# Kernel optimization log

Measured on AMD Instinct MI355X. Metric: run time of the kernel, lower is better.

The kernel has to match this reference:

```python
"""Hybrid streaming-encoder residual block (Griffin-style parallel gated branches).

Per layer:
  mixer sub-layer : adaLN-modulated RMSNorm -> ONE combined input projection whose
                    columns feed (A) multi-scale retention (chunkwise recurrent, xPos/rotary
                    q/k, per-head RMS group norm, swish output gate) and (B) forgetting
                    attention (FoX, data-dependent cumulative log-forget bias, no positional
                    encoding), plus two per-channel sigmoid branch gates. Each branch is
                    projected to D_MODEL, the branches are merged by their gates, then ONE
                    output projection, adaLN gate, residual add.
  channel sub-layer: adaLN-modulated RMSNorm -> SwiGLU FFN -> adaLN gate -> residual add.
Final RMSNorm.

Inputs:  x (BATCH, SEQ, D_MODEL) f32, c (BATCH, D_MODEL) f32, per-layer weights stacked on DEPTH.
Output:  (BATCH, SEQ, D_MODEL).
Causality: retention is chunk-causal (full within a CHUNK, decay gamma^|t-s|); FoX is
per-frame causal (s <= t); FFN is pointwise.
"""
import math
import jax, jax.numpy as jnp
from jax import lax
import numpy as np

D_MODEL = 1024
BATCH = 2
SEQ = 8192
DEPTH = 1

CHUNK = 64
Q_BLOCK = 128
RET_HEADS = 4
RET_DK = 128
RET_DV = 256
RET_QK = RET_HEADS * RET_DK
RET_V = RET_HEADS * RET_DV
FOX_HEADS = 8
FOX_DH = 128
FOX_W = FOX_HEADS * FOX_DH
D_FF = (((8 * D_MODEL + 2) // 3 + 255) // 256) * 256
ROPE_THETA = 10000.0
EPS = 1e-6
SPLIT = (RET_QK, RET_QK, RET_V, RET_V, FOX_W, FOX_W, FOX_W, FOX_HEADS, D_MODEL, D_MODEL)
D_IN = 2 * RET_QK + 2 * RET_V + 3 * FOX_W + FOX_HEADS + 2 * D_MODEL


def rms_norm(x, w):
    xf = x.astype(jnp.float32)
    y = xf * lax.rsqrt(jnp.mean(xf * xf, axis=-1, keepdims=True) + EPS)
    return (y * w.astype(jnp.float32)).astype(x.dtype)


def modulate(h, shift, scale):
    return h * (1.0 + scale[:, None, :]) + shift[:, None, :]


def rotary(x, pos):
    half = x.shape[-1] // 2
    freqs = ROPE_THETA ** (-jnp.arange(half, dtype=jnp.float32) / half)
    ang = pos.astype(jnp.float32)[:, None] * freqs[None, :]
    cos = jnp.cos(ang)[None, :, None, :]
    sin = jnp.sin(ang)[None, :, None, :]
    xf = x.astype(jnp.float32)
    x1, x2 = xf[..., :half], xf[..., half:]
    return jnp.concatenate([x1 * cos - x2 * sin, x1 * sin + x2 * cos], axis=-1).astype(x.dtype)


def retention(q, k, v):
    """Chunkwise-recurrent multi-scale retention, chunk-causal.
    q,k (B,S,H,dk), v (B,S,H,dv) -> (B,S,H,dv) float32.
    Weight of key s for query t: gamma_h^|t-s| if chunk(s) <= chunk(t) else 0."""
    B, S, H, dk = q.shape
    dv = v.shape[-1]
    N = S // CHUNK
    log_gamma = jnp.log(1.0 - jnp.exp2(-5.0 - jnp.arange(H, dtype=jnp.float32)))
    qc = q.astype(jnp.float32).reshape(B, N, CHUNK, H, dk)
    kc = k.astype(jnp.float32).reshape(B, N, CHUNK, H, dk)
    vc = v.astype(jnp.float32).reshape(B, N, CHUNK, H, dv)
    idx = jnp.arange(CHUNK, dtype=jnp.float32)
    d_intra = jnp.exp(log_gamma[:, None, None] * jnp.abs(idx[:, None] - idx[None, :]))
    scores = jnp.einsum('bnihd,bnjhd->bnhij', qc, kc) * d_intra
    intra = jnp.einsum('bnhij,bnjhe->bnihe', scores, vc)
    k_dec = jnp.exp(log_gamma[None, :] * (CHUNK - idx)[:, None])
    summ = jnp.einsum('bnjhd,bnjhe->bnhde', kc * k_dec[None, None, :, :, None], vc)
    chunk_decay = jnp.exp(log_gamma * CHUNK)[None, :, None, None]

    def step(state, a):
        return chunk_decay * state + a, state

    _, s_in = lax.scan(step, jnp.zeros((B, H, dk, dv), jnp.float32), jnp.moveaxis(summ, 1, 0))
    s_in = jnp.moveaxis(s_in, 0, 1)
    q_dec = jnp.exp(log_gamma[None, :] * idx[:, None])
    inter = jnp.einsum('bnihd,bnhde->bnihe', qc * q_dec[None, None, :, :, None], s_in)
    return (intra + inter).reshape(B, S, H, dv)


def forgetting_attention(q, k, v, log_f):
    """FoX softmax attention: logit[t,s] = q_t.k_s/sqrt(d) + sum_{s<j<=t} log f_j, s <= t.
    q,k,v (B,S,H,d), log_f (B,S,H) float32 -> (B,S,H*d)."""
    B, S, H, d = q.shape
    nq = S // Q_BLOCK
    scale = 1.0 / math.sqrt(d)
    F = jnp.cumsum(log_f, axis=1).transpose(0, 2, 1)
    kt = k.transpose(0, 2, 1, 3)
    vt = v.transpose(0, 2, 1, 3)
    qb = jnp.moveaxis(q.transpose(0, 2, 1, 3).reshape(B, H, nq, Q_BLOCK, d), 2, 0)
    Fqb = jnp.moveaxis(F.reshape(B, H, nq, Q_BLOCK), 2, 0)
    kpos = jnp.arange(S)
    posb = kpos.reshape(nq, Q_BLOCK)

    def block(args):
        qi, fi, pi = args
        s = jnp.einsum('bhqd,bhkd->bhqk', qi, kt).astype(jnp.float32) * scale
        s = s + fi[..., :, None] - F[:, :, None, :]
        s = jnp.where((pi[:, None] >= kpos[None, :])[None, None], s, -jnp.inf)
        p = jax.nn.softmax(s, axis=-1)
        return jnp.einsum('bhqk,bhkd->bhqd', p.astype(vt.dtype), vt)

    out = lax.map(block, (qb, Fqb, posb))
    out = jnp.moveaxis(out, 0, 2).reshape(B, H, S, d).transpose(0, 2, 1, 3)
    return out.reshape(B, S, H * d)


def setup_inputs(seed: int = 0) -> dict:
    key = jax.random.key(seed)
    ks = jax.random.split(key, 16)
    f32 = jnp.float32
    L, D = DEPTH, D_MODEL
    nrm = lambda k, shape, fan: jax.random.normal(k, shape, f32) * (fan ** -0.5)
    return {
        "x": jax.random.normal(ks[0], (BATCH, SEQ, D), f32),
        "c": jax.random.normal(ks[1], (BATCH, D), f32),
        "ada_w": nrm(ks[2], (L, D, 6 * D), D) * 0.5,
        "ada_b": 0.01 * jax.random.normal(ks[3], (L, 6 * D), f32),
        "norm1_w": 1.0 + 0.01 * jax.random.normal(ks[4], (L, D), f32),
        "w_in": nrm(ks[5], (L, D, D_IN), D),
        "b_f": 1.0 + 3.0 * jax.random.uniform(ks[6], (L, FOX_HEADS), f32),
        "ret_proj": nrm(ks[7], (L, RET_V, D), RET_V),
        "fox_proj": nrm(ks[8], (L, FOX_W, D), FOX_W),
        "w_out": nrm(ks[9], (L, D, D), D),
        "norm2_w": 1.0 + 0.01 * jax.random.normal(ks[10], (L, D), f32),
        "w_gate": nrm(ks[11], (L, D, D_FF), D),
        "w_up": nrm(ks[12], (L, D, D_FF), D),
        "w_down": nrm(ks[13], (L, D_FF, D), D_FF),
        "norm_f_w": 1.0 + 0.01 * jax.random.normal(ks[14], (D,), f32),
    }


def reference(x, c, ada_w, ada_b, norm1_w, w_in, b_f, ret_proj, fox_proj, w_out,
              norm2_w, w_gate, w_up, w_down, norm_f_w):
    B, S, D = x.shape
    pos = jnp.arange(S)
    offs = [int(o) for o in np.cumsum(SPLIT)[:-1]]
    c_act = jax.nn.silu(c)
    for l in range(DEPTH):
        mod = c_act @ ada_w[l] + ada_b[l]
        sh1, sc1, g1, sh2, sc2, g2 = jnp.split(mod, 6, axis=-1)

        h = modulate(rms_norm(x, norm1_w[l]), sh1, sc1)
        z = h @ w_in[l]
        rq, rk, rv, rg, fq, fk, fv, ff, gr, gf = jnp.split(z, offs, axis=-1)

        rq = rotary(rq.reshape(B, S, RET_HEADS, RET_DK), pos)
        rk = rotary(rk.reshape(B, S, RET_HEADS, RET_DK), pos) * (RET_DK ** -0.5)
        ro = retention(rq, rk, rv.reshape(B, S, RET_HEADS, RET_DV))
        ro = ro * lax.rsqrt(jnp.mean(ro * ro, axis=-1, keepdims=True) + EPS)
        y_ret = (jax.nn.silu(rg.astype(jnp.float32)) * ro.reshape(B, S, RET_V)).astype(x.dtype)

        log_f = jax.nn.log_sigmoid((ff + b_f[l]).astype(jnp.float32))
        y_fox = forgetting_attention(fq.reshape(B, S, FOX_HEADS, FOX_DH),
                                     fk.reshape(B, S, FOX_HEADS, FOX_DH),
                                     fv.reshape(B, S, FOX_HEADS, FOX_DH), log_f)

        merged = jax.nn.sigmoid(gr) * (y_ret @ ret_proj[l]) + jax.nn.sigmoid(gf) * (y_fox @ fox_proj[l])
        x = x + g1[:, None, :] * (merged @ w_out[l])

        h2 = modulate(rms_norm(x, norm2_w[l]), sh2, sc2)
        ffn = (jax.nn.silu(h2 @ w_gate[l]) * (h2 @ w_up[l])) @ w_down[l]
        x = x + g2[:, None, :] * ffn
    return rms_norm(x, norm_f_w)
```

## Files before the change

### kernel.hip

```cpp
#include <hip/hip_runtime.h>
#include <hip/hip_cooperative_groups.h>
#include <hip/hip_bf16.h>
#include <cstdio>
#include <cstdint>
namespace cg = cooperative_groups;
#ifndef PROBE_A
#define PROBE_A 0
#endif
#ifndef PROBE_G
#define PROBE_G 0
#endif
#ifndef PROBE_R
#define PROBE_R 0
#endif
#ifndef PROBE_T
#define PROBE_T 0
#endif
#ifndef PROBE_D
#define PROBE_D 0
#endif
#ifndef PROBE_S
#define PROBE_S 0
#endif
#ifndef PROBE_F
// ... 439 lines not shown
}
__device__ __forceinline__ void block(const BlockRef& cur, const BlockRef& nxt, char* lds, Seam& S) {
    int tid = threadIdx.x; asm volatile("" : "+v"(tid)); const int wid = __builtin_amdgcn_readfirstlane(tid >> 6), lane = tid & 63, r32 = lane & 31, hi = lane >> 5;
    const int NT = (cur.P0 + QB) / KVBLK;
    const int qlo = cur.P0 + wid * QBLK, qm = qlo + r32 - 4 * hi;
    char* V_lds = lds; char* K_lds = lds + 2 * SHM_V; char* G_lds = lds + LDS_G;
    float* ws = (float*)(lds + 2 * SHM_V + 2 * SHM_K) + wid * 64; float* li_l = ws, * al_l = ws + 32;
    float m_reg = -1e30f, l_reg = 0; f32x16 o[4] = {};
    const int sr = tid >> 4, sc = (tid & 15) * 8, vst0 = v_st(sr, sc), vst1 = v_st(32 + sr, sc), kws = KSWZ(sr, sc * 2);
    const unsigned loff = (unsigned)(sr * KVP + sc) * 2u, goff = (unsigned)sr * 4u, qoff = (unsigned)(r32 * QP + hi * 8) * 2u;
    const int vb0 = (int)(uintptr_t)V_lds + v_rd_base(lane);
    const bf16_t* Kh = cur.K; const bf16_t* Vh = cur.V; const float* Gh = cur.G;
    const float gq = Gh[cur.P0];
#define RESC(a) do { if (__any((a) < 1.f)) { if (hi == 0) al_l[r32] = (a); asm volatile("s_waitcnt lgkmcnt(0)" ::: "memory");              \
                     for (int d_ = 0; d_ < 4; ++d_) for (int r = 0; r < 16; ++r) o[d_][r] *= al_l[crow(r, hi)]; } } while (0)
#define KBASE(t) ((t) * KVBLK)
#define MASKT(P0_, P1_, t) do { const int kb_ = KBASE(t); if (kb_ + KVBLK - 1 > qlo) mask_tile(P0_, P1_, qm - kb_); } while (0)
    constexpr int NQL = 8;
#define SEAM_K0() do { VMWN(NQL); SWRITE_HK(0); SBAR(); } while (0)
    f32x16 pA0, pA1, pB0, pB1; float mnA, mnB, alA, alB; bf16x8 pa0, pa1, pa2, pa3;
    SWRITE_HV(0); SBAR();
    if (NT > 1) { SLOAD_H(Kh, Vh, Gh, gq, KBASE(1)); }
    SBAR(); qkt<0>(pA0, pA1, K_lds, G_lds, r32, hi, S.qr);
    MASKT(pA0, pA1, 0); partialSM(pA0, pA1, m_reg, mnA, alA);
    if (NT > 1) { VMW(); SWRITE_H(1); }
    __syncthreads();
#define HALF_STEP(PX0, PX1, mnX, alX, PY0, PY1, alY, t, KB, VB, SB) do {                                                      \
        SBAR(); qkt<KB>(PX0, PX1, K_lds, G_lds, r32, hi, S.qr);                                             \
        finishSM(PY0, PY1, alY, l_reg, pa0, pa1, pa2, pa3); SBAR();                                                           \
        if ((t) + 1 < NT) { SLOAD_H(Kh, Vh, Gh, gq, KBASE((t) + 1)); SBAR(); }                                               \
        pv_tile<VB>(o, vb0, pa0, pa1, pa2, pa3); MASKT(PX0, PX1, (t)); partialSM(PX0, PX1, m_reg, mnX, alX);                                        \
        __syncthreads();                                                                                                      \
        if ((t) + 1 < NT) { VMW(); SWRITE_H(SB); }                                                                          \
        RESC(alX); __syncthreads(); } while (0)
    for (int t = 1; t + 1 < NT; t += 2) {
        HALF_STEP(pB0, pB1, mnB, alB, pA0, pA1, alA, t, 1, 0, 0);
        HALF_STEP(pA0, pA1, mnA, alA, pB0, pB1, alB, t + 1, 0, 1, 1);
    }
    { SBAR(); qkt<1>(pB0, pB1, K_lds, G_lds, r32, hi, S.qr); SBAR(); }
    SLOAD_H(nxt.K, nxt.V, nxt.G, nxt.G[nxt.P0], 0); SBAR();
    { const bf16_t* qb_ = nxt.Q + (size_t)(wid * QBLK) * QP;
#pragma unroll
    for (int d0 = 0; d0 < 8; ++d0) S.qr[d0] = ldu(qb_ + d0 * 16, qoff); }
    SBAR();
    finishSM(pA0, pA1, alA, l_reg, pa0, pa1, pa2, pa3); SBAR();
    pv_tile<0>(o, vb0, pa0, pa1, pa2, pa3);
    { MASKT(pB0, pB1, NT - 1); partialSM(pB0, pB1, m_reg, mnB, alB); __syncthreads(); RESC(alB);
      finishSM(pB0, pB1, alB, l_reg, pa0, pa1, pa2, pa3); SBAR(); pv_tile<1>(o, vb0, pa0, pa1, pa2, pa3); }
    SBAR(); SEAM_K0();
    if (hi == 0) li_l[r32] = l_reg; asm volatile("s_waitcnt lgkmcnt(0)" ::: "memory");
    float rli[16];
#pragma unroll
    for (int r = 0; r < 16; ++r) rli[r] = __builtin_amdgcn_rcpf(li_l[crow(r, hi)]);
    bf16_t* Ow = cur.O + (size_t)(wid * QBLK) * QP;
    unsigned ooff = (unsigned)(4 * hi * QP + r32) * 2u; asm volatile("" : "+v"(ooff));
#pragma unroll
    for (int r = 0; r < 16; ++r) { char* orp = (char*)(Ow + (size_t)((r & 3) + 8 * (r >> 2)) * QP);
#pragma unroll
        for (int d0 = 0; d0 < 4; ++d0) { const float v = o[d0][r] * rli[r];
            const float vn = __shfl_xor(v, 1);
            if ((r32 & 1) == 0) *(unsigned*)(orp + ooff + d0 * 64) = cvtpk_a(v, vn); } }
    __syncthreads();
#undef RESC
#undef KBASE
#undef MASKT
#undef SEAM_K0
#undef HALF_STEP
}
#undef ROW
#undef VMW
#undef VMWN
#undef SLOAD_H
#undef SWRITE_HK
#undef SWRITE_HV
#undef SWRITE_H
#undef KSWZ
#undef SBAR
}

namespace ret {
constexpr int PQ = 272, PT = 144, PO = 528;
constexpr int L_Q = 0, L_K = 64 * PQ, L_KT = L_K + 64 * PQ, L_VT = L_KT + 128 * PT, L_P = L_VT + 256 * PT, L_O = L_P + 64 * PT, L_END = L_O + 64 * PO;
static_assert(L_END <= 140000, "retention LDS");
__device__ __forceinline__ int crow(int r, int hi) { return (r & 3) + 8 * (r >> 2) + 4 * hi; }
#define MF32(a, b, c) __builtin_amdgcn_mfma_f32_32x32x16_bf16((a), (b), (c), 0, 0, 0)
__device__ __forceinline__ bf16x8 ld16(const LAS unsigned char* p) { return *(const LAS bf16x8*)p; }
template <bool PH2, bool DRY = false>
__device__ __forceinline__ void unit(int bh, int g, const bf16_t* RQK, const bf16_t* RV, bf16_t* YB, float* GS, LAS unsigned char* lds, bf16_t* dummy = nullptr) {
    int tid = threadIdx.x; asm volatile("" : "+v"(tid)); const int w = __builtin_amdgcn_readfirstlane(tid >> 6), lane = tid & 63, r32 = lane & 31, hi = lane >> 5;
    const int b = bh >> 2, h = bh & 3;
    const float lg = log2f(1.0f - exp2f(-5.0f - (float)h));
    const float dchunk = exp2f(64.f * lg);
    f32x16 st[4];
#pragma unroll
    for (int db = 0; db < 4; ++db) st[db] = f32x16{};
    if (PH2) {
        const float dgrp = exp2f(512.f * lg);
        for (int gp = 0; gp < g; ++gp) { const float* src = GS + ((size_t)(bh * 16 + gp) * 128) * 256 + 32 * w + r32;
#pragma unroll
            for (int db = 0; db < 4; ++db)
#pragma unroll
                for (int r = 0; r < 16; ++r) st[db][r] = st[db][r] * dgrp + src[(size_t)(32 * db + crow(r, hi)) * 256]; }
    }
    const int sj = tid & 63, sc0 = tid >> 6;
    const int r32_0 = r32, hi_0 = hi, sj_0 = sj;
    for (int ci = 0; ci < 8; ++ci) {
        const size_t tok0 = (size_t)b * SEQ + (size_t)(g * 8 + ci) * 64;
        int r32 = r32_0, hi = hi_0, sj = sj_0; asm volatile("" : "+v"(r32), "+v"(hi), "+v"(sj));
        const float kdec = exp2f((64.f - (float)sj) * lg);
        {
            const bf16_t* rowp = RQK + (tok0 + sj) * 1024 + h * 128;
#pragma unroll
            for (int m = 0; m < 2; ++m) { const int c = sc0 + 8 * m;
                const u32x4 kv = *(const u32x4*)(rowp + 512 + c * 8);
                if (PH2) { const u32x4 qv = *(const u32x4*)(rowp + c * 8);
                    *(LAS u32x4*)(lds + L_Q + sj * PQ + c * 16) = qv; *(LAS u32x4*)(lds + L_K + sj * PQ + c * 16) = kv; }
                const unsigned kw[4] = {kv.x, kv.y, kv.z, kv.w};
#pragma unroll
                for (int q = 0; q < 4; ++q) { const unsigned pk = cvtpk(bflo(kw[q]) * kdec, bfhi(kw[q]) * kdec);
                    *(LAS unsigned short*)(lds + L_KT + (c * 8 + 2 * q) * PT + sj * 2) = (unsigned short)(pk & 0xffffu);
                    *(LAS unsigned short*)(lds + L_KT + (c * 8 + 2 * q + 1) * PT + sj * 2) = (unsigned short)(pk >> 16); } }
            const bf16_t* vrow = RV + (tok0 + sj) * 1024 + h * 256;
#pragma unroll
            for (int m = 0; m < 4; ++m) { const int c = sc0 + 8 * m; const u32x4 vv = *(const u32x4*)(vrow + c * 8);
                const unsigned vw[4] = {vv.x, vv.y, vv.z, vv.w};
#pragma unroll
                for (int q = 0; q < 4; ++q) {
                    *(LAS unsigned short*)(lds + L_VT + (c * 8 + 2 * q) * PT + sj * 2) = (unsigned short)(vw[q] & 0xffffu);
                    *(LAS unsigned short*)(lds + L_VT + (c * 8 + 2 * q + 1) * PT + sj * 2) = (unsigned short)(vw[q] >> 16); } }
        }
        __syncthreads();
        if (PH2) {
            if (w < 4) { const int ib = w >> 1, jb = w & 1; f32x16 s = f32x16{};
#pragma unroll
                for (int k0 = 0; k0 < 8; ++k0) s = MF32(ld16(lds + L_Q + (32 * ib + r32) * PQ + (k0 * 16 + 8 * hi) * 2), ld16(lds + L_K + (32 * jb + r32) * PQ + (k0 * 16 + 8 * hi) * 2), s);
                const int j = 32 * jb + r32;
#pragma unroll
                for (int r = 0; r < 16; ++r) { const int i = 32 * ib + crow(r, hi); const int dd = i > j ? i - j : j - i;
                    const float pv = s[r] * exp2f((float)dd * lg);
                    *(LAS unsigned short*)(lds + L_P + i * PT + j * 2) = (unsigned short)(cvtpk(pv, 0.f) & 0xffffu); } }
            __syncthreads();
            bf16x8 sb[4][2];
#pragma unroll
            for (int db = 0; db < 4; ++db)
#pragma unroll
                for (int kk = 0; kk < 2; ++kk) { u32x4 p; p.x = cvtpk(st[db][8 * kk + 0], st[db][8 * kk + 1]); p.y = cvtpk(st[db][8 * kk + 2], st[db][8 * kk + 3]);
                    p.z = cvtpk(st[db][8 * kk + 4], st[db][8 * kk + 5]); p.w = cvtpk(st[db][8 * kk + 6], st[db][8 * kk + 7]); sb[db][kk] = __builtin_bit_cast(bf16x8, p); }
#pragma unroll
            for (int ib = 0; ib < 2; ++ib) {
                f32x16 ao = f32x16{}, ai = f32x16{};
#pragma unroll
                for (int k0 = 0; k0 < 4; ++k0) ao = MF32(ld16(lds + L_P + (32 * ib + r32) * PT + (k0 * 16 + 8 * hi) * 2), ld16(lds + L_VT + (32 * w + r32) * PT + (k0 * 16 + 8 * hi) * 2), ao);
#pragma unroll
                for (int db = 0; db < 4; ++db)
#pragma unroll
                    for (int kk = 0; kk < 2; ++kk) { const LAS unsigned char* qp = lds + L_Q + (32 * ib + r32) * PQ + (32 * db + 16 * kk + 4 * hi) * 2;
                        const u32x2 lo = *(const LAS u32x2*)qp, hi2 = *(const LAS u32x2*)(qp + 16); u32x4 a; a.x = lo.x; a.y = lo.y; a.z = hi2.x; a.w = hi2.y;
                        ai = MF32(__builtin_bit_cast(bf16x8, a), sb[db][kk], ai); }
                __builtin_amdgcn_sched_barrier(0);
#pragma unroll
                for (int r = 0; r < 16; ++r) { const int i = 32 * ib + crow(r, hi); const float ov = ao[r] + exp2f((float)i * lg) * ai[r];
                    *(LAS unsigned short*)(lds + L_O + i * PO + (32 * w + r32) * 2) = (unsigned short)(cvtpk(ov, 0.f) & 0xffffu); }
                __builtin_amdgcn_sched_barrier(0);
            }
        }
#pragma unroll
        for (int db = 0; db < 4; ++db) { f32x16 s = st[db] * dchunk;
#pragma unroll
            for (int k0 = 0; k0 < 4; ++k0) s = MF32(ld16(lds + L_KT + (32 * db + r32) * PT + (k0 * 16 + 8 * hi) * 2), ld16(lds + L_VT + (32 * w + r32) * PT + (k0 * 16 + 8 * hi) * 2), s);
            st[db] = s; __builtin_amdgcn_sched_barrier(0); }
        __syncthreads();
        if (PH2) {
            int tid_o = tid; asm volatile("" : "+v"(tid_o)); const int i = tid_o >> 3, seg = tid_o & 7;
            const LAS unsigned char* op = lds + L_O + i * PO + seg * 64;
            float v[32]; float ss = 0.f;
#pragma unroll
            for (int q = 0; q < 4; ++q) { const u32x4 ow = *(const LAS u32x4*)(op + q * 16); const unsigned oo[4] = {ow.x, ow.y, ow.z, ow.w};
#pragma unroll
                for (int z = 0; z < 4; ++z) { v[q * 8 + 2 * z] = bflo(oo[z]); v[q * 8 + 2 * z + 1] = bfhi(oo[z]); } }
#pragma unroll
            for (int z = 0; z < 32; ++z) ss += v[z] * v[z];
            ss += __shfl_xor(ss, 1); ss += __shfl_xor(ss, 2); ss += __shfl_xor(ss, 4);
            const float rstd = 1.0f / sqrtf(ss * (1.0f / 256.0f) + EPS);
            bf16_t* yp = YB + (tok0 + i) * 2048 + h * 256 + seg * 32;
#pragma unroll
            for (int q = 0; q < 4; ++q) { const u32x4 gw = *(const u32x4*)(yp + q * 8); const unsigned gg[4] = {gw.x, gw.y, gw.z, gw.w}; u32x4 o;
                unsigned oo[4];
#pragma unroll
                for (int z = 0; z < 4; ++z) oo[z] = cvtpk(bflo(gg[z]) * v[q * 8 + 2 * z] * rstd, bfhi(gg[z]) * v[q * 8 + 2 * z + 1] * rstd);
                o.x = oo[0]; o.y = oo[1]; o.z = oo[2]; o.w = oo[3]; *(u32x4*)((DRY ? dummy + i * 2048 + seg * 32 : yp) + q * 8) = o; }
            __syncthreads();
        }
    }
    if (!PH2) { float* dst = GS + ((size_t)(bh * 16 + g) * 128) * 256 + 32 * w + r32;
#pragma unroll
        for (int db = 0; db < 4; ++db)
#pragma unroll
            for (int r = 0; r < 16; ++r) dst[(size_t)(32 * db + crow(r, hi)) * 256] = st[db][r]; }
}
#undef MF32
}


#define XB_TMO      128
#define XB_XCNT(j)  (256  + 64 * (j))
#define XB_XSUB(j)  (1280 + 64 * (j))
#define XB_XGEN(j)  (2304 + 64 * (j))
#define XB_TOP      3328
#define XB_TOPGEN   3392
#define XCD_BAR_WORDS 3456
#define XB_SPIN_CAP (1u << 18)
__device__ __forceinline__ unsigned xb_ld(unsigned* p)              { return __hip_atomic_load(p, __ATOMIC_RELAXED, __HIP_MEMORY_SCOPE_AGENT); }
__device__ __forceinline__ unsigned xb_add(unsigned* p, unsigned v) { return __hip_atomic_fetch_add(p, v, __ATOMIC_RELAXED, __HIP_MEMORY_SCOPE_AGENT); }
__device__ __forceinline__ unsigned xb_xcc_id() { return (unsigned)__builtin_amdgcn_s_getreg((3 << 11) | 20) & 0xFu; }
#define XB_SPIN(cond, bar) do { unsigned _sp = 0; while (cond) { __builtin_amdgcn_s_sleep(1); \
    if ((++_sp & 255u) == 0u) { if (xb_ld(&(bar)[XB_TMO])) break; if (_sp > XB_SPIN_CAP) { atomicAdd(&(bar)[XB_TMO], 1u); break; } } } } while (0)
struct XcdBarrier { unsigned* bar; unsigned x; volatile LAS unsigned* st; };
__device__ __forceinline__ XcdBarrier xcd_barrier_post(unsigned* bar, volatile LAS unsigned* st) {
    XcdBarrier b; b.bar = bar; b.x = xb_xcc_id(); b.st = st;
    if (threadIdx.x == 0) (void)xb_add(&bar[XB_XCNT(b.x)], 1u);
    return b;
}
__device__ __forceinline__ void xcd_barrier_complete(unsigned* bar, unsigned x, unsigned& nloc, unsigned& nx) {
    const unsigned G = gridDim.x * gridDim.y * gridDim.z;
    unsigned sum, cnt, mine, sp = 0u;
    for (;;) {
        sum = 0u; cnt = 0u; mine = 0u;
#pragma unroll
        for (unsigned j = 0; j < 16; ++j) { const unsigned c = xb_ld(&bar[XB_XCNT(j)]); sum += c; cnt += (c > 0u) ? 1u : 0u; mine = (j == x) ? c : mine; }
        if (sum == G) break;
        __builtin_amdgcn_s_sleep(1);
        if ((++sp & 255u) == 0u) { if (xb_ld(&bar[XB_TMO])) break; if (sp > XB_SPIN_CAP) { atomicAdd(&bar[XB_TMO], 1u); break; } }
    }
    nloc = mine > 0u ? mine : 1u; nx = cnt > 0u ? cnt : 1u;
}
__device__ __forceinline__ void xcd_barrier(const XcdBarrier& b) {
    asm volatile("s_waitcnt vmcnt(0)" ::: "memory");
    __syncthreads();
    if (threadIdx.x == 0) {
        unsigned* bar = b.bar;
        __builtin_amdgcn_s_waitcnt(0);
        unsigned nloc = b.st[0], nx = b.st[1];
        if (nloc == 0u) { xcd_barrier_complete(bar, b.x, nloc, nx); b.st[0] = nloc; b.st[1] = nx; }
        const unsigned old = xb_add(&bar[XB_XSUB(b.x)], 1u);
        const unsigned gen = old / nloc;
        if (old + 1u == (gen + 1u) * nloc) {
            __builtin_amdgcn_fence(__ATOMIC_RELEASE, "agent");
            asm volatile("s_waitcnt vmcnt(0)" ::: "memory");
            const unsigned og = xb_add(&bar[XB_TOP], 1u);
            const unsigned tg = og / nx;
            if (og + 1u == (tg + 1u) * nx) xb_add(&bar[XB_TOPGEN], 1u);
            else XB_SPIN(xb_ld(&bar[XB_TOPGEN]) == tg, bar);
            __builtin_amdgcn_fence(__ATOMIC_ACQUIRE, "agent");
            xb_add(&bar[XB_XGEN(b.x)], 1u);
            asm volatile("s_waitcnt vmcnt(0)" ::: "memory");
        } else {
            XB_SPIN(xb_ld(&bar[XB_XGEN(b.x)]) == gen, bar);
            __builtin_amdgcn_fence(__ATOMIC_ACQUIRE, "agent");
            asm volatile("s_waitcnt vmcnt(0)" ::: "memory");
        }
    }
    __syncthreads();
}

__device__ __forceinline__ void transpose_item(const float* colp, int ldw, int k0, bf16_t* WT, size_t ldt, int n0, LAS float* scr, int lane) {
#pragma unroll 8
    for (int i = 0; i < 32; ++i) { const int kk = 2 * i + (lane >> 5); scr[kk * 33 + (lane & 31)] = colp[(size_t)(k0 + kk) * ldw]; }
    LDS_WAIT(); asm volatile("" ::: "memory");
    const int c = lane & 7;
#pragma unroll
    for (int j = 0; j < 4; ++j) { const int n = (lane >> 3) + 8 * j; const LAS float* s = scr + (8 * c) * 33 + n;
        u32x4 o; o.x = cvtpk(s[0 * 33], s[1 * 33]); o.y = cvtpk(s[2 * 33], s[3 * 33]); o.z = cvtpk(s[4 * 33], s[5 * 33]); o.w = cvtpk(s[6 * 33], s[7 * 33]);
        *(u32x4*)(WT + (size_t)(n0 + n) * ldt + k0 + 8 * c) = o; }
    LDS_WAIT(); asm volatile("" ::: "memory");
}
__device__ __forceinline__ int in_srccol(int j) {
    if (j < 1024) { const int jj = j & 127; return (j & ~127) + (jj & 1) * 64 + (jj >> 1); }
    if (j < 6144) return j;
    return j + 8;
}
template <bool SILU>
__device__ __forceinline__ void gemv_item(const float* W, int ldw, int col0, const float* v0, const float* v1, const float* bias, float* out0, float* out1, int ostride, LAS float* red) {
    const int tid = threadIdx.x, w = tid >> 6, lane = tid & 63;
    float a0 = 0.f, a1 = 0.f; const float* wp = W + (size_t)(128 * w) * ldw + col0 + lane;
#pragma unroll 8
    for (int k = 0; k < 128; ++k) { float x0 = v0[128 * w + k], x1 = v1[128 * w + k]; if (SILU) { x0 = siluf_(x0); x1 = siluf_(x1); }
        const float wv = wp[(size_t)k * ldw]; a0 += x0 * wv; a1 += x1 * wv; }
    red[(w * 2 + 0) * 64 + lane] = a0; red[(w * 2 + 1) * 64 + lane] = a1;
    __syncthreads();
    if (w == 0) { float s0 = bias ? bias[col0 + lane] : 0.f, s1 = s0;
#pragma unroll
        for (int q = 0; q < 8; ++q) { s0 += red[(q * 2) * 64 + lane]; s1 += red[(q * 2 + 1) * 64 + lane]; }
        out0[(size_t)lane * ostride] = s0; out1[(size_t)lane * ostride] = s1; }
    __syncthreads();
}

struct Args { const float *x, *c, *ada_w, *ada_b, *norm1_w, *w_in, *b_f, *ret_proj, *fox_proj, *w_out, *norm2_w, *w_gate, *w_up, *w_down, *norm_f_w; float* out; unsigned char* ws; };

__global__ void __launch_bounds__(512) mega_fwd(Args a) {
    extern __shared__ __attribute__((aligned(16))) unsigned char lds_raw[];
    cg::grid_group grid = cg::this_grid();
    LAS unsigned char* lds = (LAS unsigned char*)lds_raw;
    const int tid = threadIdx.x, lane = tid & 63, wave = __builtin_amdgcn_readfirstlane(tid >> 6);
    const int G = gridDim.x, bx = blockIdx.x;
    const int vcu = (G % 8 == 0) ? (bx % 8) * (G / 8) + bx / 8 : bx;
    const int gw = vcu * 8 + wave, NGW = G * 8;
    unsigned char* ws = a.ws;
    float* MOD = (float*)(ws + WS_MOD); float* BIAS2 = (float*)(ws + WS_BIAS2); float* LOGF = (float*)(ws + WS_LOGF); float* GC = (float*)(ws + WS_G);
    bf16_t* WIN_T = (bf16_t*)(ws + WS_WIN); bf16_t* PROJ_T = (bf16_t*)(ws + WS_PROJ); bf16_t* WOUT_T = (bf16_t*)(ws + WS_WOUT); bf16_t* WDOWN_T = (bf16_t*)(ws + WS_WDOWN);
    float* SSQ = (float*)(ws + WS_SSQ); bf16_t* HB = (bf16_t*)(ws + WS_H); float* GS = (float*)(ws + WS_H); bf16_t* RQK = (bf16_t*)(ws + WS_RQK); bf16_t* RV = (bf16_t*)(ws + WS_RV);
    bf16_t* YB = (bf16_t*)(ws + WS_YB); bf16_t* FK = (bf16_t*)(ws + WS_FK); bf16_t* FV = (bf16_t*)(ws + WS_FV); bf16_t* GRF = (bf16_t*)a.out;
    bf16_t* MERGED = (bf16_t*)(ws + WS_H); bf16_t* A2 = (bf16_t*)(ws + WS_RQK); bf16_t* ACT = (bf16_t*)(ws + WS_RV); bf16_t* GU_T = (bf16_t*)(ws + WS_WIN);
    { volatile LAS unsigned* misc = (volatile LAS unsigned*)(lds + LDS_BYTES - 256); if (tid < 8) misc[tid] = 0u; }
    __syncthreads();
    XcdBarrier xbar = xcd_barrier_post((unsigned*)(ws + WS_BAR), (volatile LAS unsigned*)(lds + LDS_BYTES - 256));
    if (a.ws == nullptr) grid.sync();
#define GSYNC() xcd_barrier(xbar)

#ifndef NO_P0
    REPEAT(PROBE_A) {
        for (int it = bx; it < 96; it += G) gemv_item<true>(a.ada_w, 6144, it * 64, a.c, a.c + 1024, a.ada_b, MOD + it * 64, MOD + 6144 + it * 64, 1, (LAS float*)lds);
        __syncthreads();
        LAS float* scr = (LAS float*)(lds + wave * 16384);
        constexpr int I_IN = 16 * 256, I_P = 16 * 32, I_DN = 44 * 32, NITEMS = I_IN + 3 * I_P + I_DN;
        for (int it = gw; it < NITEMS; it += NGW) {
            int r = it;
            if (r < I_IN) { const int kb = r / 256, nb = r % 256; transpose_item(a.w_in + in_srccol(nb * 32 + (lane & 31)), DINW, kb * 64, WIN_T, 1024, nb * 32, scr, lane); continue; } r -= I_IN;
            if (r < I_P) { const int kb = r / 32, nb = r % 32; transpose_item(a.ret_proj + nb * 32 + (lane & 31), 1024, kb * 64, PROJ_T, 2048, nb * 32, scr, lane); continue; } r -= I_P;
            if (r < I_P) { const int kb = r / 32, nb = r % 32; transpose_item(a.fox_proj + nb * 32 + (lane & 31), 1024, kb * 64, PROJ_T + 1024, 2048, nb * 32, scr, lane); continue; } r -= I_P;
            if (r < I_P) { const int kb = r / 32, nb = r % 32; transpose_item(a.w_out + nb * 32 + (lane & 31), 1024, kb * 64, WOUT_T, 1024, nb * 32, scr, lane); continue; } r -= I_P;
            { const int kb = r / 32, nb = r % 32; transpose_item(a.w_down + nb * 32 + (lane & 31), 1024, kb * 64, WDOWN_T, DFF, nb * 32, scr, lane); }
        }
    }
#endif
    GSYNC();
#ifndef NO_P1
    REPEAT(PROBE_A) {
        for (int it = bx; it < 88; it += G) { const int s = it >= 44, cb = (it - 44 * s) * 64;
            gemv_item<false>(s ? a.w_up : a.w_gate, DFF, cb, MOD + 3072, MOD + 6144 + 3072, nullptr, BIAS2 + 2 * cb + s, BIAS2 + NGU + 2 * cb + s, 2, (LAS float*)lds); }
        int lane1 = lane; asm volatile("" : "+v"(lane1));
        float wff[16][8];
#pragma unroll
        for (int j = 0; j < 4; ++j)
#pragma unroll
            for (int q = 0; q < 4; ++q) { const float* p = a.w_in + (size_t)(4 * lane1 + 256 * j + q) * DINW + 6144; const f32x4 w0 = *(const f32x4*)p, w1 = *(const f32x4*)(p + 4);
                wff[4 * j + q][0] = w0[0]; wff[4 * j + q][1] = w0[1]; wff[4 * j + q][2] = w0[2]; wff[4 * j + q][3] = w0[3]; wff[4 * j + q][4] = w1[0]; wff[4 * j + q][5] = w1[1]; wff[4 * j + q][6] = w1[2]; wff[4 * j + q][7] = w1[3]; }
        const float bfl = a.b_f[lane1 & 7];
        for (int m = gw; m < MTOK; m += NGW) {
            const int b = m >> 13; const float* mod = MOD + b * 6144;
            const f32x4* xr = (const f32x4*)(a.x + (size_t)m * DM) + lane1;
            f32x4 v[4]; float s = 0.f;
#pragma unroll
            for (int j = 0; j < 4; ++j) { v[j] = xr[64 * j]; s += (v[j][0] * v[j][0] + v[j][1] * v[j][1]) + (v[j][2] * v[j][2] + v[j][3] * v[j][3]); }
            const float rstd = 1.0f / sqrtf(wave_sum(s) * (1.0f / DM) + EPS);
            float p8[8] = {0.f, 0.f, 0.f, 0.f, 0.f, 0.f, 0.f, 0.f};
            unsigned long long* o8 = (unsigned long long*)(HB + (size_t)m * DM) + lane1;
#pragma unroll
            for (int j = 0; j < 4; ++j) { const int col = 4 * lane1 + 256 * j;
                const f32x4 nw = *(const f32x4*)(a.norm1_w + col), sh = *(const f32x4*)(mod + col), sc = *(const f32x4*)(mod + 1024 + col);
                const f32x4 hv = (v[j] * rstd * nw) * (sc + 1.0f) + sh;
                o8[64 * j] = (unsigned long long)cvtpk(hv[0], hv[1]) | ((unsigned long long)cvtpk(hv[2], hv[3]) << 32);
#pragma unroll
                for (int q = 0; q < 4; ++q)
#pragma unroll
                    for (int hh = 0; hh < 8; ++hh) p8[hh] += hv[q] * wff[4 * j + q][hh]; }
#pragma unroll
            for (int hh = 0; hh < 8; ++hh) p8[hh] = wave_sum(p8[hh]);
            float mine = p8[0];
#pragma unroll
            for (int hh = 1; hh < 8; ++hh) mine = (lane1 & 7) == hh ? p8[hh] : mine;
            if (lane1 < 8) { const float z = mine + bfl; LOGF[(size_t)m * 8 + lane1] = fminf(z, 0.f) - log1pf(__expf(-fabsf(z))); }
        }
    }
#endif
    GSYNC();
#ifndef NO_P2
    REPEAT(PROBE_G) {
        if (bx < 16) {
            const int b = bx >> 3, hh = bx & 7; const int s0 = tid * 16; float vals[16]; double tot = 0.0;
#pragma unroll
            for (int i = 0; i < 16; ++i) { vals[i] = LOGF[((size_t)b * SEQ + s0 + i) * 8 + hh]; tot += (double)vals[i]; }
            double incl = tot;
#pragma unroll
            for (int o = 1; o < 64; o <<= 1) { const double t2 = __shfl_up(incl, o); if (lane >= o) incl += t2; }
            LAS double* wsum = (LAS double*)lds;
            if (lane == 63) wsum[wave] = incl;
            __syncthreads();
            double run = incl - tot;
            for (int q = 0; q < wave; ++q) run += wsum[q];
#pragma unroll
            for (int i = 0; i < 16; ++i) { run += (double)vals[i]; GC[(size_t)bx * SEQ + s0 + i] = (float)(run * 11.313708498984761); }
            __syncthreads();
        }
        pg8::Gemm g{HB, WIN_T, MTOK, NIN, DM}; pg8::StaticOrder S; S.init(MTOK, NIN, G, bx);
        EpiIn E{RQK, RV, YB, FK, FV, GRF};
        pg8::gemm_phase<EpiIn, pg8::StaticOrder>(lds, g, S, E);
    }
#endif
    GSYNC();
#ifndef NO_P3A
    REPEAT(PROBE_A) {
        LAS float* scr = (LAS float*)(lds + wave * 16384);
        for (int it = gw; it < 16 * 176; it += NGW) { const int kb = it / 176, nb = it % 176; const int np = nb * 32 + (lane & 31);
            transpose_item(((np & 1) ? a.w_up : a.w_gate) + (np >> 1), DFF, kb * 64, GU_T, 1024, nb * 32, scr, lane); }
        __syncthreads();
        for (int u = bx; u < 120; u += G) { const int bh = u / 15, g = u % 15; ret::unit<false>(bh, g, RQK, RV, YB, GS, lds); }
    }
#endif
    GSYNC();
#ifndef NO_P3B
    {
#ifndef NO_RET2
        if (PROBE_R) { for (int u = bx; u < 128; u += G) ret::unit<true, true>(u >> 4, u & 15, RQK, RV, YB, GS, lds, (bf16_t*)(ws + 48 * MiB)); __syncthreads(); }
        for (int u = bx; u < 128; u += G) ret::unit<true>(u >> 4, u & 15, RQK, RV, YB, GS, lds);
        __syncthreads();
#endif
#ifndef NO_ATT
        char* alds = (char*)lds_raw;
        for (int dry = PROBE_T ? 1 : 0; dry >= 0; --dry) if (vcu < 256) {
            int L = vcu, pass = 0;
#define FOX_REF(R, L_, pass_) do { const int bh_ = (L_) >> 4, x_ = (L_) & 15, b_ = bh_ >> 3, h_ = bh_ & 7, qb_ = (pass_) ? 31 - x_ : x_; \
                (R).K = FK + (size_t)b_ * SEQ * 1024 + h_ * 128; (R).V = FV + (size_t)b_ * SEQ * 1024 + h_ * 128; (R).G = GC + (size_t)bh_ * SEQ; \
                (R).Q = YB + ((size_t)b_ * SEQ + (size_t)qb_ * 256) * 2048 + 1024 + h_ * 128; (R).O = dry ? (bf16_t*)(ws + 48 * MiB) : const_cast<bf16_t*>((R).Q); (R).P0 = qb_ * 256; } while (0)
            fox::BlockRef cur; FOX_REF(cur, L, 0);
            fox::Seam S;
            fox::prime(cur, alds, S);
            for (;;) {
                const bool more_pass = pass == 0, more_item = L + G < 256, last = !more_pass && !more_item;
                int Ln = L, passn = pass + 1; if (!more_pass) { passn = 0; Ln = more_item ? L + G : L; }
                fox::BlockRef nxt = cur; if (!last) FOX_REF(nxt, Ln, passn);
                fox::block(cur, nxt, alds, S);
                if (last) break;
                cur = nxt; L = Ln; pass = passn;
            }
#undef FOX_REF
            asm volatile("s_waitcnt vmcnt(0)" ::: "memory");
            __syncthreads();
        }
#endif
    }
#endif
    GSYNC();
#ifndef NO_P4
    REPEAT(PROBE_F) {
        pg8::Gemm g{YB, PROJ_T, MTOK, DM, 2048}; pg8::StaticOrder S; S.init(MTOK, DM, G, bx);
        EpiMerge E{GRF, MERGED};
        pg8::gemm_phase<EpiMerge, pg8::StaticOrder>(lds, g, S, E);
    }
#endif
    GSYNC();
#ifndef NO_P5
    REPEAT(PROBE_F) {
        pg8::Gemm g{MERGED, WOUT_T, MTOK, DM, DM}; pg8::StaticOrder S; S.init(MTOK, DM, G, bx);
        EpiWout E{a.x, MOD, a.norm2_w, a.out, A2, SSQ};
        pg8::gemm_phase<EpiWout, pg8::StaticOrder>(lds, g, S, E);
    }
#endif
    GSYNC();
#ifndef NO_P6
    REPEAT(PROBE_F) {
        pg8::Gemm g{A2, GU_T, MTOK, NGU, DM}; pg8::StaticOrder S; S.init(MTOK, NGU, G, bx);
        EpiGU E{SSQ, BIAS2, ACT};
        pg8::gemm_phase<EpiGU, pg8::StaticOrder>(lds, g, S, E);
    }
#endif
    GSYNC();
#ifndef NO_P7
    {
        pg8::Gemm g{ACT, WDOWN_T, MTOK, DM, DFF}; pg8::StaticOrder S; S.init(MTOK, DM, G, bx);
        if (PROBE_D) { EpiDown E0{MOD, a.out, (float*)(ws + 32 * MiB)}; pg8::gemm_phase<EpiDown, pg8::StaticOrder>(lds, g, S, E0); }
        EpiDown E{MOD, a.out, a.out};
        pg8::gemm_phase<EpiDown, pg8::StaticOrder>(lds, g, S, E);
    }
#endif
    GSYNC();
#ifndef NO_P8
    {
        int lane8 = lane; asm volatile("" : "+v"(lane8));
        for (int m = gw; m < MTOK; m += NGW) {
            f32x4* xr = (f32x4*)(a.out + (size_t)m * DM) + lane8;
            f32x4 v[4]; float s = 0.f;
#pragma unroll
            for (int j = 0; j < 4; ++j) { v[j] = xr[64 * j]; s += (v[j][0] * v[j][0] + v[j][1] * v[j][1]) + (v[j][2] * v[j][2] + v[j][3] * v[j][3]); }
            const float rstd = 1.0f / sqrtf(wave_sum(s) * (1.0f / DM) + EPS);
#pragma unroll
            for (int j = 0; j < 4; ++j) { const f32x4 nw = *(const f32x4*)(a.norm_f_w + 4 * lane8 + 256 * j); xr[64 * j] = v[j] * rstd * nw; }
        }
    }
#endif
    if (PROBE_S) { for (int q = 0; q < 9; ++q) GSYNC(); }
}

extern "C" void kernel_launch(void* const* d_in, const int* in_sizes, int n_in, void* d_out, int out_size, void* d_ws, size_t ws_size, hipStream_t stream) {
    static int grid = 0;
    if (grid == 0) {
        if (n_in != 15 || out_size != MTOK * DM || ws_size < WS_END) { fprintf(stderr, "kernel_launch: unexpected shapes (n_in %d out %d ws %zu)\n", n_in, out_size, ws_size); grid = -1; return; }
        int dev = 0, cus = 0, per_cu = 0;
        (void)hipGetDevice(&dev); (void)hipDeviceGetAttribute(&cus, hipDeviceAttributeMultiprocessorCount, dev);
        (void)hipFuncSetAttribute((const void*)mega_fwd, hipFuncAttributeMaxDynamicSharedMemorySize, LDS_BYTES);
        if (hipOccupancyMaxActiveBlocksPerMultiprocessor(&per_cu, (const void*)mega_fwd, 512, LDS_BYTES) != hipSuccess || per_cu < 1) { fprintf(stderr, "kernel_launch: occupancy query failed\n"); per_cu = 1; }
        (void)hipGetLastError();
        if (per_cu > 1) per_cu = 1;
        grid = cus * per_cu;
    }
    if (grid < 0) return;
    (void)hipMemsetAsync((char*)d_ws + WS_BAR, 0, 16384, stream);
    Args a{};
    a.x = (const float*)d_in[0]; a.c = (const float*)d_in[1]; a.ada_w = (const float*)d_in[2]; a.ada_b = (const float*)d_in[3]; a.norm1_w = (const float*)d_in[4];
    a.w_in = (const float*)d_in[5]; a.b_f = (const float*)d_in[6]; a.ret_proj = (const float*)d_in[7]; a.fox_proj = (const float*)d_in[8]; a.w_out = (const float*)d_in[9];
    a.norm2_w = (const float*)d_in[10]; a.w_gate = (const float*)d_in[11]; a.w_up = (const float*)d_in[12]; a.w_down = (const float*)d_in[13]; a.norm_f_w = (const float*)d_in[14];
    a.out = (float*)d_out; a.ws = (unsigned char*)d_ws;
    void* args[] = {&a};
    hipError_t e = hipLaunchCooperativeKernel((const void*)mega_fwd, dim3(grid), dim3(512), args, LDS_BYTES, stream);
    if (e != hipSuccess) fprintf(stderr, "kernel_launch: cooperative launch failed: %s (grid %d)\n", hipGetErrorString(e), grid);
}
```

Measured before the change: 1.337 ms.

## Shrink retention chunk groups, add parallel state scan, prefetch loads across phases

```diff
diff --git a/kernel.hip b/kernel.hip
--- a/kernel.hip
+++ b/kernel.hip
@@ -545,6 +545,7 @@
 constexpr int PQ = 272, PT = 144, PO = 528;
 constexpr int L_Q = 0, L_K = 64 * PQ, L_KT = L_K + 64 * PQ, L_VT = L_KT + 128 * PT, L_P = L_VT + 256 * PT, L_O = L_P + 64 * PT, L_END = L_O + 64 * PO;
 static_assert(L_END <= 140000, "retention LDS");
+constexpr int NCH = 4, NGRP = 128 / NCH;
 __device__ __forceinline__ int crow(int r, int hi) { return (r & 3) + 8 * (r >> 2) + 4 * hi; }
 #define MF32(a, b, c) __builtin_amdgcn_mfma_f32_32x32x16_bf16((a), (b), (c), 0, 0, 0)
 __device__ __forceinline__ bf16x8 ld16(const LAS unsigned char* p) { return *(const LAS bf16x8*)p; }
@@ -557,42 +558,50 @@
     f32x16 st[4];
 #pragma unroll
     for (int db = 0; db < 4; ++db) st[db] = f32x16{};
-    if (PH2) {
-        const float dgrp = exp2f(512.f * lg);
-        for (int gp = 0; gp < g; ++gp) { const float* src = GS + ((size_t)(bh * 16 + gp) * 128) * 256 + 32 * w + r32;
-#pragma unroll
-            for (int db = 0; db < 4; ++db)
-#pragma unroll
-                for (int r = 0; r < 16; ++r) st[db][r] = st[db][r] * dgrp + src[(size_t)(32 * db + crow(r, hi)) * 256]; }
+    if (PH2 && g > 0) {
+        const float* src = GS + ((size_t)(bh * NGRP + g - 1) * 128) * 256 + 32 * w + r32;
+#pragma unroll
+        for (int db = 0; db < 4; ++db)
+#pragma unroll
+            for (int r = 0; r < 16; ++r) st[db][r] = src[(size_t)(32 * db + crow(r, hi)) * 256];
     }
     const int sj = tid & 63, sc0 = tid >> 6;
     const int r32_0 = r32, hi_0 = hi, sj_0 = sj;
-    for (int ci = 0; ci < 8; ++ci) {
-        const size_t tok0 = (size_t)b * SEQ + (size_t)(g * 8 + ci) * 64;
+    u32x4 pq[2], pk[2], pvv[4], prg[4];
+#define RET_LOAD(cix) do { const size_t t0_ = (size_t)b * SEQ + (size_t)(g * NCH + (cix)) * 64; const bf16_t* rowp_ = RQK + (t0_ + sj_0) * 1024 + h * 128; const bf16_t* vrow_ = RV + (t0_ + sj_0) * 1024 + h * 256; \
+        _Pragma("unroll") for (int m = 0; m < 2; ++m) { pk[m] = *(const u32x4*)(rowp_ + 512 + (sc0 + 8 * m) * 8); if (PH2) pq[m] = *(const u32x4*)(rowp_ + (sc0 + 8 * m) * 8); } \
+        _Pragma("unroll") for (int m = 0; m < 4; ++m) pvv[m] = *(const u32x4*)(vrow_ + (sc0 + 8 * m) * 8); } while (0)
+    RET_LOAD(0);
+    for (int ci = 0; ci < NCH; ++ci) {
+        const size_t tok0 = (size_t)b * SEQ + (size_t)(g * NCH + ci) * 64;
         int r32 = r32_0, hi = hi_0, sj = sj_0; asm volatile("" : "+v"(r32), "+v"(hi), "+v"(sj));
         const float kdec = exp2f((64.f - (float)sj) * lg);
         {
-            const bf16_t* rowp = RQK + (tok0 + sj) * 1024 + h * 128;
 #pragma unroll
             for (int m = 0; m < 2; ++m) { const int c = sc0 + 8 * m;
-                const u32x4 kv = *(const u32x4*)(rowp + 512 + c * 8);
-                if (PH2) { const u32x4 qv = *(const u32x4*)(rowp + c * 8);
-                    *(LAS u32x4*)(lds + L_Q + sj * PQ + c * 16) = qv; *(LAS u32x4*)(lds + L_K + sj * PQ + c * 16) = kv; }
+                const u32x4 kv = pk[m];
+                if (PH2) { *(LAS u32x4*)(lds + L_Q + sj * PQ + c * 16) = pq[m]; *(LAS u32x4*)(lds + L_K + sj * PQ + c * 16) = kv; }
                 const unsigned kw[4] = {kv.x, kv.y, kv.z, kv.w};
 #pragma unroll
-                for (int q = 0; q < 4; ++q) { const unsigned pk = cvtpk(bflo(kw[q]) * kdec, bfhi(kw[q]) * kdec);
-                    *(LAS unsigned short*)(lds + L_KT + (c * 8 + 2 * q) * PT + sj * 2) = (unsigned short)(pk & 0xffffu);
-                    *(LAS unsigned short*)(lds + L_KT + (c * 8 + 2 * q + 1) * PT + sj * 2) = (unsigned short)(pk >> 16); } }
-            const bf16_t* vrow = RV + (tok0 + sj) * 1024 + h * 256;
-#pragma unroll
-            for (int m = 0; m < 4; ++m) { const int c = sc0 + 8 * m; const u32x4 vv = *(const u32x4*)(vrow + c * 8);
+                for (int q = 0; q < 4; ++q) { const unsigned pkk = cvtpk(bflo(kw[q]) * kdec, bfhi(kw[q]) * kdec);
+                    *(LAS unsigned short*)(lds + L_KT + (c * 8 + 2 * q) * PT + sj * 2) = (unsigned short)(pkk & 0xffffu);
+                    *(LAS unsigned short*)(lds + L_KT + (c * 8 + 2 * q + 1) * PT + sj * 2) = (unsigned short)(pkk >> 16); } }
+#pragma unroll
+            for (int m = 0; m < 4; ++m) { const int c = sc0 + 8 * m; const u32x4 vv = pvv[m];
                 const unsigned vw[4] = {vv.x, vv.y, vv.z, vv.w};
 #pragma unroll
                 for (int q = 0; q < 4; ++q) {
                     *(LAS unsigned short*)(lds + L_VT + (c * 8 + 2 * q) * PT + sj * 2) = (unsigned short)(vw[q] & 0xffffu);
                     *(LAS unsigned short*)(lds + L_VT + (c * 8 + 2 * q + 1) * PT + sj * 2) = (unsigned short)(vw[q] >> 16); } }
+            if (ci + 1 < NCH) RET_LOAD(ci + 1);
+            if (PH2) { const bf16_t* yp_ = YB + (tok0 + (tid >> 3)) * 2048 + h * 256 + (tid & 7) * 32;
+#pragma unroll
+                for (int q = 0; q < 4; ++q) prg[q] = *(const u32x4*)(yp_ + q * 8); }
         }
         __syncthreads();
+        bf16x8 vf[4];
+#pragma unroll
+        for (int k0 = 0; k0 < 4; ++k0) vf[k0] = ld16(lds + L_VT + (32 * w + r32) * PT + (k0 * 16 + 8 * hi) * 2);
         if (PH2) {
             if (w < 4) { const int ib = w >> 1, jb = w & 1; f32x16 s = f32x16{};
 #pragma unroll
@@ -613,7 +622,7 @@
             for (int ib = 0; ib < 2; ++ib) {
                 f32x16 ao = f32x16{}, ai = f32x16{};
 #pragma unroll
-                for (int k0 = 0; k0 < 4; ++k0) ao = MF32(ld16(lds + L_P + (32 * ib + r32) * PT + (k0 * 16 + 8 * hi) * 2), ld16(lds + L_VT + (32 * w + r32) * PT + (k0 * 16 + 8 * hi) * 2), ao);
+                for (int k0 = 0; k0 < 4; ++k0) ao = MF32(ld16(lds + L_P + (32 * ib + r32) * PT + (k0 * 16 + 8 * hi) * 2), vf[k0], ao);
 #pragma unroll
                 for (int db = 0; db < 4; ++db)
 #pragma unroll
@@ -630,7 +639,7 @@
 #pragma unroll
         for (int db = 0; db < 4; ++db) { f32x16 s = st[db] * dchunk;
 #pragma unroll
-            for (int k0 = 0; k0 < 4; ++k0) s = MF32(ld16(lds + L_KT + (32 * db + r32) * PT + (k0 * 16 + 8 * hi) * 2), ld16(lds + L_VT + (32 * w + r32) * PT + (k0 * 16 + 8 * hi) * 2), s);
+            for (int k0 = 0; k0 < 4; ++k0) s = MF32(ld16(lds + L_KT + (32 * db + r32) * PT + (k0 * 16 + 8 * hi) * 2), vf[k0], s);
             st[db] = s; __builtin_amdgcn_sched_barrier(0); }
         __syncthreads();
         if (PH2) {
@@ -647,7 +656,7 @@
             const float rstd = 1.0f / sqrtf(ss * (1.0f / 256.0f) + EPS);
             bf16_t* yp = YB + (tok0 + i) * 2048 + h * 256 + seg * 32;
 #pragma unroll
-            for (int q = 0; q < 4; ++q) { const u32x4 gw = *(const u32x4*)(yp + q * 8); const unsigned gg[4] = {gw.x, gw.y, gw.z, gw.w}; u32x4 o;
+            for (int q = 0; q < 4; ++q) { const u32x4 gw = prg[q]; const unsigned gg[4] = {gw.x, gw.y, gw.z, gw.w}; u32x4 o;
                 unsigned oo[4];
 #pragma unroll
                 for (int z = 0; z < 4; ++z) oo[z] = cvtpk(bflo(gg[z]) * v[q * 8 + 2 * z] * rstd, bfhi(gg[z]) * v[q * 8 + 2 * z + 1] * rstd);
@@ -655,13 +664,14 @@
             __syncthreads();
         }
     }
-    if (!PH2) { float* dst = GS + ((size_t)(bh * 16 + g) * 128) * 256 + 32 * w + r32;
+    if (!PH2) { float* dst = GS + ((size_t)(bh * NGRP + g) * 128) * 256 + 32 * w + r32;
 #pragma unroll
         for (int db = 0; db < 4; ++db)
 #pragma unroll
             for (int r = 0; r < 16; ++r) dst[(size_t)(32 * db + crow(r, hi)) * 256] = st[db][r]; }
 }
 #undef MF32
+#undef RET_LOAD
 }
 
 
@@ -809,12 +819,18 @@
             for (int q = 0; q < 4; ++q) { const float* p = a.w_in + (size_t)(4 * lane1 + 256 * j + q) * DINW + 6144; const f32x4 w0 = *(const f32x4*)p, w1 = *(const f32x4*)(p + 4);
                 wff[4 * j + q][0] = w0[0]; wff[4 * j + q][1] = w0[1]; wff[4 * j + q][2] = w0[2]; wff[4 * j + q][3] = w0[3]; wff[4 * j + q][4] = w1[0]; wff[4 * j + q][5] = w1[1]; wff[4 * j + q][6] = w1[2]; wff[4 * j + q][7] = w1[3]; }
         const float bfl = a.b_f[lane1 & 7];
+        f32x4 v[4], vn[4];
+        if (gw < MTOK) { const f32x4* xr0 = (const f32x4*)(a.x + (size_t)gw * DM) + lane1;
+#pragma unroll
+            for (int j = 0; j < 4; ++j) v[j] = xr0[64 * j]; }
         for (int m = gw; m < MTOK; m += NGW) {
             const int b = m >> 13; const float* mod = MOD + b * 6144;
-            const f32x4* xr = (const f32x4*)(a.x + (size_t)m * DM) + lane1;
-            f32x4 v[4]; float s = 0.f;
-#pragma unroll
-            for (int j = 0; j < 4; ++j) { v[j] = xr[64 * j]; s += (v[j][0] * v[j][0] + v[j][1] * v[j][1]) + (v[j][2] * v[j][2] + v[j][3] * v[j][3]); }
+            if (m + NGW < MTOK) { const f32x4* xrn = (const f32x4*)(a.x + (size_t)(m + NGW) * DM) + lane1;
+#pragma unroll
+                for (int j = 0; j < 4; ++j) vn[j] = xrn[64 * j]; }
+            float s = 0.f;
+#pragma unroll
+            for (int j = 0; j < 4; ++j) { s += (v[j][0] * v[j][0] + v[j][1] * v[j][1]) + (v[j][2] * v[j][2] + v[j][3] * v[j][3]); }
             const float rstd = 1.0f / sqrtf(wave_sum(s) * (1.0f / DM) + EPS);
             float p8[8] = {0.f, 0.f, 0.f, 0.f, 0.f, 0.f, 0.f, 0.f};
             unsigned long long* o8 = (unsigned long long*)(HB + (size_t)m * DM) + lane1;
@@ -833,6 +849,8 @@
 #pragma unroll
             for (int hh = 1; hh < 8; ++hh) mine = (lane1 & 7) == hh ? p8[hh] : mine;
             if (lane1 < 8) { const float z = mine + bfl; LOGF[(size_t)m * 8 + lane1] = fminf(z, 0.f) - log1pf(__expf(-fabsf(z))); }
+#pragma unroll
+            for (int j = 0; j < 4; ++j) v[j] = vn[j];
         }
     }
 #endif
@@ -867,24 +885,36 @@
         for (int it = gw; it < 16 * 176; it += NGW) { const int kb = it / 176, nb = it % 176; const int np = nb * 32 + (lane & 31);
             transpose_item(((np & 1) ? a.w_up : a.w_gate) + (np >> 1), DFF, kb * 64, GU_T, 1024, nb * 32, scr, lane); }
         __syncthreads();
-        for (int u = bx; u < 120; u += G) { const int bh = u / 15, g = u % 15; ret::unit<false>(bh, g, RQK, RV, YB, GS, lds); }
-    }
-#endif
+        for (int u = bx; u < 8 * 31; u += G) { const int bh = u / 31, g = u % 31; ret::unit<false>(bh, g, RQK, RV, YB, GS, lds); }
+    }
+#endif
+    GSYNC();
+    {
+        const int gt = vcu * 512 + tid;
+        if (gt < 8 * 16384) { const int bh = gt >> 14, pr = gt & 16383; const float lg = log2f(1.0f - exp2f(-5.0f - (float)(bh & 3))); const float dg = exp2f(64.f * ret::NCH * lg);
+            f32x2* p = (f32x2*)(GS + (size_t)bh * ret::NGRP * 32768) + pr; f32x2 v[31];
+#pragma unroll
+            for (int q = 0; q < 31; ++q) v[q] = p[(size_t)q * 16384];
+            f32x2 run = v[0];
+#pragma unroll
+            for (int q = 1; q < 31; ++q) { run = run * dg + v[q]; p[(size_t)q * 16384] = run; }
+        }
+    }
     GSYNC();
 #ifndef NO_P3B
     {
 #ifndef NO_RET2
-        if (PROBE_R) { for (int u = bx; u < 128; u += G) ret::unit<true, true>(u >> 4, u & 15, RQK, RV, YB, GS, lds, (bf16_t*)(ws + 48 * MiB)); __syncthreads(); }
-        for (int u = bx; u < 128; u += G) ret::unit<true>(u >> 4, u & 15, RQK, RV, YB, GS, lds);
+        if (PROBE_R) { for (int u = bx; u < 256; u += G) ret::unit<true, true>(u >> 5, u & 31, RQK, RV, YB, GS, lds, (bf16_t*)(ws + 14 * MiB)); __syncthreads(); }
+        for (int u = bx; u < 256; u += G) ret::unit<true>(u >> 5, u & 31, RQK, RV, YB, GS, lds);
         __syncthreads();
 #endif
 #ifndef NO_ATT
         char* alds = (char*)lds_raw;
         for (int dry = PROBE_T ? 1 : 0; dry >= 0; --dry) if (vcu < 256) {
             int L = vcu, pass = 0;
-#define FOX_REF(R, L_, pass_) do { const int bh_ = (L_) >> 4, x_ = (L_) & 15, b_ = bh_ >> 3, h_ = bh_ & 7, qb_ = (pass_) ? 31 - x_ : x_; \
+#define FOX_REF(R, L_, pass_) do { const int bh_ = (L_) >> 4, x_ = (L_) & 15, b_ = bh_ >> 3, h_ = bh_ & 7, qb_ = (pass_) ? x_ : 31 - x_;     \
                 (R).K = FK + (size_t)b_ * SEQ * 1024 + h_ * 128; (R).V = FV + (size_t)b_ * SEQ * 1024 + h_ * 128; (R).G = GC + (size_t)bh_ * SEQ; \
-                (R).Q = YB + ((size_t)b_ * SEQ + (size_t)qb_ * 256) * 2048 + 1024 + h_ * 128; (R).O = dry ? (bf16_t*)(ws + 48 * MiB) : const_cast<bf16_t*>((R).Q); (R).P0 = qb_ * 256; } while (0)
+                (R).Q = YB + ((size_t)b_ * SEQ + (size_t)qb_ * 256) * 2048 + 1024 + h_ * 128; (R).O = dry ? (bf16_t*)(ws + 14 * MiB) : const_cast<bf16_t*>((R).Q); (R).P0 = qb_ * 256; } while (0)
             fox::BlockRef cur; FOX_REF(cur, L, 0);
             fox::Seam S;
             fox::prime(cur, alds, S);
@@ -940,14 +970,19 @@
 #ifndef NO_P8
     {
         int lane8 = lane; asm volatile("" : "+v"(lane8));
-        for (int m = gw; m < MTOK; m += NGW) {
-            f32x4* xr = (f32x4*)(a.out + (size_t)m * DM) + lane8;
-            f32x4 v[4]; float s = 0.f;
-#pragma unroll
-            for (int j = 0; j < 4; ++j) { v[j] = xr[64 * j]; s += (v[j][0] * v[j][0] + v[j][1] * v[j][1]) + (v[j][2] * v[j][2] + v[j][3] * v[j][3]); }
-            const float rstd = 1.0f / sqrtf(wave_sum(s) * (1.0f / DM) + EPS);
-#pragma unroll
-            for (int j = 0; j < 4; ++j) { const f32x4 nw = *(const f32x4*)(a.norm_f_w + 4 * lane8 + 256 * j); xr[64 * j] = v[j] * rstd * nw; }
+        for (int m0 = gw; m0 < MTOK; m0 += 4 * NGW) {
+            f32x4 v[4][4];
+#pragma unroll
+            for (int i = 0; i < 4; ++i) { const int m = m0 + i * NGW; if (m < MTOK) { const f32x4* xr = (const f32x4*)(a.out + (size_t)m * DM) + lane8;
+#pragma unroll
+                for (int j = 0; j < 4; ++j) v[i][j] = xr[64 * j]; } }
+#pragma unroll
+            for (int i = 0; i < 4; ++i) { const int m = m0 + i * NGW; if (m < MTOK) { f32x4* xr = (f32x4*)(a.out + (size_t)m * DM) + lane8; float s = 0.f;
+#pragma unroll
+                for (int j = 0; j < 4; ++j) s += (v[i][j][0] * v[i][j][0] + v[i][j][1] * v[i][j][1]) + (v[i][j][2] * v[i][j][2] + v[i][j][3] * v[i][j][3]);
+                const float rstd = 1.0f / sqrtf(wave_sum(s) * (1.0f / DM) + EPS);
+#pragma unroll
+                for (int j = 0; j < 4; ++j) { const f32x4 nw = *(const f32x4*)(a.norm_f_w + 4 * lane8 + 256 * j); xr[64 * j] = v[i][j] * rstd * nw; } } }
         }
     }
 #endif
```

Result: no change. 1.330 ms (-0.5%).
